# Kernel optimization log

Measured on AMD Instinct MI355X. Metric: run time of the kernel, lower is better.

Reference implementation:

```python
"""One inference step (prompt group + sample group) of a hybrid gated-parallel decoder trunk.

Per layer (post-norm, DeepNorm residual scaling, adaLN conditioning on c):
  x <- LN1(alpha*x + 0.5*g1*SwiGLU_1(x*(1+s1)+b1))            (macaron half-step FFN)
  u  = x*(1+s2)+b2
  x <- LN2(alpha*x + g2*W_out(sig(gA)*P_A(RG-LRU branch) + sig(gB)*P_B(chunk-gMLP branch)))
  x <- LN3(alpha*x + 0.5*g3*SwiGLU_2(x*(1+s3)+b3))            (macaron half-step FFN)
The two token mixers read the same modulated input u through ONE combined input projection
whose columns are split into [rnn_x | rnn_gate | gmlp_u | gmlp_v | gate_A | gate_B].

Inputs:
  x_prompt   (BATCH, SEQ, D_MODEL)          positions 0..SEQ-1
  x_sample   (DEC_BATCH, DEC_SEQ, D_MODEL)  positions PAST_LEN..PAST_LEN+DEC_SEQ-1
  state_conv (DEPTH, DEC_BATCH, CONV_W-1, D_RNN)  last 3 conv-input rows of the RG-LRU branch
  state_h    (DEPTH, DEC_BATCH, D_RNN)            RG-LRU hidden state after PAST_LEN tokens
  c_prompt   (BATCH, D_MODEL), c_sample (DEC_BATCH, D_MODEL)  conditioning vectors
  weights (leading DEPTH axis).
Outputs (tuple):
  y_prompt        (BATCH, SEQ, D_MODEL)
  y_sample        (DEC_BATCH, DEC_SEQ, D_MODEL)
  new_conv_prompt (DEPTH, BATCH, CONV_W-1, D_RNN)
  new_h_prompt    (DEPTH, BATCH, D_RNN)
  new_conv_sample (DEPTH, DEC_BATCH, CONV_W-1, D_RNN)
  new_h_sample    (DEPTH, DEC_BATCH, D_RNN)
  new_v_sample    (DEPTH, DEC_BATCH, DEC_SEQ, D_GMLP)  normalised v rows of the new chunk
"""
import jax, jax.numpy as jnp
from jax import lax

D_MODEL = 2048
BATCH = 4
SEQ = 2048
DEPTH = 1
DEC_BATCH = 128
DEC_SEQ = 4

D_RNN = D_MODEL // 2
RNN_BLOCKS = 16
RNN_BW = D_RNN // RNN_BLOCKS
CONV_W = 4
LRU_C = 8.0
D_GMLP = D_MODEL // 2
CHUNK = 128
GMLP_GROUPS = 8
GMLP_GW = D_GMLP // GMLP_GROUPS
D_FF = 5632
ALPHA = (2.0 * DEPTH) ** 0.25
BETA = (8.0 * DEPTH) ** -0.25
LN_EPS = 1e-5
N_MOD = 9
IN_COLS = 2 * D_RNN + 2 * D_GMLP + 2 * D_MODEL


def layer_norm(x, g, b):
    xf = x.astype(jnp.float32)
    mu = jnp.mean(xf, axis=-1, keepdims=True)
    var = jnp.mean(jnp.square(xf - mu), axis=-1, keepdims=True)
    y = (xf - mu) * lax.rsqrt(var + LN_EPS)
    return (y * g.astype(jnp.float32) + b.astype(jnp.float32)).astype(x.dtype)


def swiglu(u, w_gu, w_down):
    gv = u @ w_gu
    g, v = jnp.split(gv, 2, axis=-1)
    return (jax.nn.silu(g) * v) @ w_down


def causal_conv(xpad, w, b):
    T = xpad.shape[1] - CONV_W + 1
    out = b
    for k in range(CONV_W):
        out = out + xpad[:, k:k + T] * w[k]
    return out


def rg_lru(x, h0, wa, ba, wx, bx, lam, reset_first):
    B, T, _ = x.shape
    f32 = jnp.float32
    xf = x.astype(f32)
    xb = xf.reshape(B, T, RNN_BLOCKS, RNN_BW)
    r = jax.nn.sigmoid(jnp.einsum('btnd,nde->btne', xb, wa.astype(f32)).reshape(B, T, D_RNN) + ba.astype(f32))
    i = jax.nn.sigmoid(jnp.einsum('btnd,nde->btne', xb, wx.astype(f32)).reshape(B, T, D_RNN) + bx.astype(f32))
    log_a = -LRU_C * r * jax.nn.softplus(-lam.astype(f32))
    a = jnp.exp(log_a)
    mult = jnp.sqrt(-jnp.expm1(2.0 * log_a))
    if reset_first:
        mult = jnp.where((jnp.arange(T) == 0)[None, :, None], 1.0, mult)
    bt = mult * i * xf

    def step(h, ab):
        a_t, b_t = ab
        h = a_t * h + b_t
        return h, h

    hT, ys = lax.scan(step, h0.astype(f32), (jnp.swapaxes(a, 0, 1), jnp.swapaxes(bt, 0, 1)))
    return jnp.swapaxes(ys, 0, 1), hT


def chunk_spatial_mix(v, w_s, b_s):
    B, T, _ = v.shape
    n = min(T, CHUNK)
    mask = jnp.tril(jnp.ones((n, n), dtype=bool))
    w = jnp.where(mask[None], w_s[:, :n, :n], 0.0)
    vb = v.reshape(B, T // n, n, GMLP_GROUPS, GMLP_GW)
    s = jnp.einsum('gts,bcsgd->bctgd', w, vb) + jnp.transpose(b_s[:, :n])[None, None, :, :, None]
    return s.reshape(B, T, D_GMLP)


def token_mixing(u, conv_buf, h0, reset_first, p):
    proj = u @ p['w_in']
    o1 = D_RNN
    o2 = o1 + D_RNN
    o3 = o2 + D_GMLP
    o4 = o3 + D_GMLP
    o5 = o4 + D_MODEL
    xr, gr, gu, gv, ga, gb = (proj[..., :o1], proj[..., o1:o2], proj[..., o2:o3],
                              proj[..., o3:o4], proj[..., o4:o5], proj[..., o5:])
    xpad = jnp.concatenate([conv_buf.astype(xr.dtype), xr], axis=1)
    new_buf = xpad[:, -(CONV_W - 1):]
    xc = causal_conv(xpad, p['conv_w'], p['conv_b'])
    y_lru, hT = rg_lru(xc, h0, p['lru_wa'], p['lru_ba'], p['lru_wx'], p['lru_bx'], p['lru_lambda'], reset_first)
    y_a = (y_lru.astype(u.dtype) * jax.nn.gelu(gr)) @ p['w_pa']
    vn = layer_norm(gv, p['gmlp_ln_g'], p['gmlp_ln_b'])
    s = chunk_spatial_mix(vn, p['gmlp_ws'], p['gmlp_bs'])
    y_b = (gu * s) @ p['w_pb']
    m = jax.nn.sigmoid(ga) * y_a + jax.nn.sigmoid(gb) * y_b
    return m @ p['w_out'], new_buf, hT.astype(u.dtype), vn


def decoder_layer(x, c, conv_buf, h0, reset_first, p):
    mod = jax.nn.silu(c) @ p['w_ada'] + p['b_ada']
    mod = mod.reshape(c.shape[0], 1, N_MOD, D_MODEL)
    sh1, sc1, g1, sh2, sc2, g2, sh3, sc3, g3 = [mod[:, :, k] for k in range(N_MOD)]
    ln_g, ln_b = p['ln_g'], p['ln_b']
    u = x * (1.0 + sc1) + sh1
    x = layer_norm(ALPHA * x + 0.5 * g1 * swiglu(u, p['ffn1_w_gu'], p['ffn1_w_down']), ln_g[0], ln_b[0])
    u = x * (1.0 + sc2) + sh2
    mix, new_buf, hT, vn = token_mixing(u, conv_buf, h0, reset_first, p)
    x = layer_norm(ALPHA * x + g2 * mix, ln_g[1], ln_b[1])
    u = x * (1.0 + sc3) + sh3
    x = layer_norm(ALPHA * x + 0.5 * g3 * swiglu(u, p['ffn2_w_gu'], p['ffn2_w_down']), ln_g[2], ln_b[2])
    return x, new_buf, hT, vn


def setup_inputs(seed: int = 0) -> dict:
    key = jax.random.key(seed)
    ks = jax.random.split(key, 32)
    f32 = jnp.float32
    L = DEPTH

    def nrm(k, shape, scale):
        return jax.random.normal(k, shape, f32) * scale

    a8 = jax.random.uniform(ks[20], (L, D_RNN), f32, 0.9, 0.999)
    a = a8 ** (1.0 / LRU_C)
    lam = jnp.log(a) - jnp.log1p(-a)
    return {
        'x_prompt': nrm(ks[0], (BATCH, SEQ, D_MODEL), 1.0),
        'x_sample': nrm(ks[1], (DEC_BATCH, DEC_SEQ, D_MODEL), 1.0),
        'state_conv': nrm(ks[2], (L, DEC_BATCH, CONV_W - 1, D_RNN), 1.0),
        'state_h': nrm(ks[3], (L, DEC_BATCH, D_RNN), 0.5),
        'c_prompt': nrm(ks[4], (BATCH, D_MODEL), 1.0),
        'c_sample': nrm(ks[5], (DEC_BATCH, D_MODEL), 1.0),
        'w_ada': nrm(ks[6], (L, D_MODEL, N_MOD * D_MODEL), 0.5 * D_MODEL ** -0.5),
        'b_ada': nrm(ks[7], (L, N_MOD * D_MODEL), 0.02),
        'ffn1_w_gu': nrm(ks[8], (L, D_MODEL, 2 * D_FF), D_MODEL ** -0.5),
        'ffn1_w_down': nrm(ks[9], (L, D_FF, D_MODEL), BETA * D_FF ** -0.5),
        'ffn2_w_gu': nrm(ks[10], (L, D_MODEL, 2 * D_FF), D_MODEL ** -0.5),
        'ffn2_w_down': nrm(ks[11], (L, D_FF, D_MODEL), BETA * D_FF ** -0.5),
        'w_in': nrm(ks[12], (L, D_MODEL, IN_COLS), D_MODEL ** -0.5),
        'conv_w': nrm(ks[13], (L, CONV_W, D_RNN), CONV_W ** -0.5),
        'conv_b': nrm(ks[14], (L, D_RNN), 0.02),
        'lru_wa': nrm(ks[15], (L, RNN_BLOCKS, RNN_BW, RNN_BW), RNN_BW ** -0.5),
        'lru_ba': nrm(ks[16], (L, D_RNN), 0.02),
        'lru_wx': nrm(ks[17], (L, RNN_BLOCKS, RNN_BW, RNN_BW), RNN_BW ** -0.5),
        'lru_bx': nrm(ks[18], (L, D_RNN), 0.02),
        'lru_lambda': lam,
        'gmlp_ln_g': 1.0 + nrm(ks[21], (L, D_GMLP), 0.02),
        'gmlp_ln_b': nrm(ks[22], (L, D_GMLP), 0.02),
        'gmlp_ws': nrm(ks[23], (L, GMLP_GROUPS, CHUNK, CHUNK), CHUNK ** -0.5),
        'gmlp_bs': 1.0 + nrm(ks[24], (L, GMLP_GROUPS, CHUNK), 0.1),
        'w_pa': nrm(ks[25], (L, D_RNN, D_MODEL), D_RNN ** -0.5),
        'w_pb': nrm(ks[26], (L, D_GMLP, D_MODEL), D_GMLP ** -0.5),
        'w_out': nrm(ks[27], (L, D_MODEL, D_MODEL), BETA * D_MODEL ** -0.5),
        'ln_g': 1.0 + nrm(ks[28], (L, 3, D_MODEL), 0.02),
        'ln_b': nrm(ks[29], (L, 3, D_MODEL), 0.02),
    }


def reference(x_prompt, x_sample, state_conv, state_h, c_prompt, c_sample,
              w_ada, b_ada, ffn1_w_gu, ffn1_w_down, ffn2_w_gu, ffn2_w_down,
              w_in, conv_w, conv_b, lru_wa, lru_ba, lru_wx, lru_bx, lru_lambda,
              gmlp_ln_g, gmlp_ln_b, gmlp_ws, gmlp_bs, w_pa, w_pb, w_out, ln_g, ln_b):
    yp, ys = x_prompt, x_sample
    bp = x_prompt.shape[0]
    conv_p, h_p, conv_s, h_s, v_s = [], [], [], [], []
    for l in range(DEPTH):
        p = {
            'w_ada': w_ada[l], 'b_ada': b_ada[l],
            'ffn1_w_gu': ffn1_w_gu[l], 'ffn1_w_down': ffn1_w_down[l],
            'ffn2_w_gu': ffn2_w_gu[l], 'ffn2_w_down': ffn2_w_down[l],
            'w_in': w_in[l], 'conv_w': conv_w[l], 'conv_b': conv_b[l],
            'lru_wa': lru_wa[l], 'lru_ba': lru_ba[l], 'lru_wx': lru_wx[l], 'lru_bx': lru_bx[l],
            'lru_lambda': lru_lambda[l],
            'gmlp_ln_g': gmlp_ln_g[l], 'gmlp_ln_b': gmlp_ln_b[l],
            'gmlp_ws': gmlp_ws[l], 'gmlp_bs': gmlp_bs[l],
            'w_pa': w_pa[l], 'w_pb': w_pb[l], 'w_out': w_out[l],
            'ln_g': ln_g[l], 'ln_b': ln_b[l],
        }
        zero_buf = jnp.zeros((bp, CONV_W - 1, D_RNN), x_prompt.dtype)
        zero_h = jnp.zeros((bp, D_RNN), jnp.float32)
        yp, cbp, hbp, _ = decoder_layer(yp, c_prompt, zero_buf, zero_h, True, p)
        ys, cbs, hbs, vns = decoder_layer(ys, c_sample, state_conv[l], state_h[l], False, p)
        conv_p.append(cbp)
        h_p.append(hbp)
        conv_s.append(cbs)
        h_s.append(hbs)
        v_s.append(vns)
    return (yp, ys, jnp.stack(conv_p), jnp.stack(h_p), jnp.stack(conv_s), jnp.stack(h_s), jnp.stack(v_s))
```

## Files before the change

kernel.hip:

```cpp
#include <hip/hip_runtime.h>
#include <hip/hip_cooperative_groups.h>
#include <cstdio>
#include <cstdint>
namespace cg = cooperative_groups;

#define REPEAT_PH -1
#ifndef ONE_LAUNCH
#define ONE_LAUNCH 1
#endif

#define LAS __attribute__((address_space(3)))
typedef unsigned short bf16_t;
typedef short bf16x8 __attribute__((ext_vector_type(8)));
typedef float f32x4 __attribute__((ext_vector_type(4)));
typedef float f32x2 __attribute__((ext_vector_type(2)));
typedef unsigned u32x4 __attribute__((ext_vector_type(4)));
typedef unsigned u32x2 __attribute__((ext_vector_type(2)));

constexpr int DM = 2048, NP = 8192, NS = 512, MR = NP + NS, DFF = 5632, DR = 1024, INC = 8192, NMOD = 9 * DM;
constexpr int SEQ = 2048, NSEG = 32, SEGL = 64;
constexpr float ALPHA = 1.189207115002721f;
constexpr float LN_EPS = 1e-5f;
constexpr int NWAVES = 8;

constexpr size_t MiB = 1u << 20;
constexpr size_t OFF_W1GU = 1 * MiB, OFF_W1D = 45 * MiB, OFF_W2GU = 67 * MiB, OFF_W2D = 111 * MiB, OFF_WIN = 133 * MiB, OFF_WPAB = 165 * MiB, OFF_WOUT = 173 * MiB;
constexpr size_t OFF_WLRU = 181 * MiB, OFF_SC = 182 * MiB, OFF_MOD = 183 * MiB, OFF_U = 201 * MiB, OFF_YAB = 235 * MiB, OFF_X = 269 * MiB, OFF_HP = 337 * MiB, OFF_WADA = 473 * MiB;
constexpr size_t OFF_HL = OFF_WADA, OFF_PP = OFF_WADA + 32 * MiB, OFF_SEG = OFF_WADA + 64 * MiB, WS_END = 545 * MiB;

constexpr size_t O_Y = 0, O_CP = 17825792, O_HP = 17838080, O_CS = 17842176, O_HS = 18235392, O_VS = 18366464;

constexpr int LDS_BYTES = 131072 + 1024;

__device__ __forceinline__ unsigned f2bf(float f) { unsigned u = __builtin_bit_cast(unsigned, f); return (u + 0x7fffu + ((u >> 16) & 1u)) >> 16; }
__device__ __forceinline__ unsigned pk2(float lo, float hi) { return f2bf(lo) | (f2bf(hi) << 16); }
__device__ __forceinline__ float bflo(unsigned w) { return __builtin_bit_cast(float, w << 16); }
__device__ __forceinline__ float bfhi(unsigned w) { return __builtin_bit_cast(float, w & 0xffff0000u); }
__device__ __forceinline__ float bf2f(bf16_t b) { return __builtin_bit_cast(float, ((unsigned)b) << 16); }
__device__ __forceinline__ float wave_sum(float v) {
#pragma unroll
    for (int o = 1; o < 64; o <<= 1) v += __shfl_xor(v, o);
    return v;
}
__device__ __forceinline__ float sigmoid_fast(float x) { return __builtin_amdgcn_rcpf(1.0f + __expf(-x)); }
__device__ __forceinline__ float gelu_tanh(float x) { const float z = 0.7978845608028654f * (x + 0.044715f * x * x * x); return x * sigmoid_fast(2.0f * z); }
__device__ __forceinline__ int modrow(int r) { return r < NP ? (r >> 11) : 4 + ((r - NP) >> 2); }
#define LDS_WAIT() asm volatile("s_waitcnt lgkmcnt(0)" ::: "memory")

namespace pg8 {
constexpr int BM = 256, BK = 64, HALF = 128, HTB = HALF * BK * 2, STAGE_BYTES = 8 * HTB, NXCD = 8, WGM = 8;
__host__ __device__ __forceinline__ int lds_byte(int r, int c) { const int st = (r >> 4) * 2 + (c >> 5), rr = r & 15, cc = c & 31, ob = rr * 64 + cc * 2; return st * 1024 + (ob ^ (((ob >> 9) & 1) << 5)); }
__host__ __device__ __forceinline__ void stage_rc(int b, int& R, int& C) { const int st = b / 1024, sb = b % 1024, swz = sb ^ (((sb >> 9) & 1) << 5); R = (st >> 1) * 16 + swz / 64; C = (st & 1) * 32 + (swz % 64) / 2; }
__host__ __device__ __forceinline__ int perm32(int rho) { const int n = rho >> 4, i = rho & 15; return 8 * (i >> 2) + 4 * n + (i & 3); }

struct Unit { const char* a; const char* b; int nt, pm, pn, ks; };
struct Gemm { int lda, ldb; };

struct TileSched {
    const char* A; const char* Bt; size_t tA, tB;
    int nM, nN, nt, nwg, G, c, s_pm0, s_nM, s_splits, s_nt;
    __device__ void init(const bf16_t* A_, const bf16_t* Bt_, int lda, int ldb, int M, int N, int K, int G_, int c_) {
        A = (const char*)A_; Bt = (const char*)Bt_; tA = (size_t)BM * lda * 2; tB = (size_t)BM * ldb * 2; nM = M / BM; nN = N / BM; nt = K / BK; nwg = nM * nN; G = G_; c = c_; s_pm0 = 0; s_nM = 0; s_splits = 0; s_nt = 0; }
    __device__ bool next(int i, Unit& u) const {
        long L = (long)i * G + c;
        if (L < nwg) {
            int wgid = (int)L; { const int q = nwg / NXCD, r = nwg % NXCD, xcd = wgid % NXCD, off = wgid / NXCD; wgid = (xcd < r ? xcd * (q + 1) : r * (q + 1) + (xcd - r) * q) + off; }
            const int nig = WGM * nN, gid = wgid / nig, fm = gid * WGM, gsz = (nM - fm) < WGM ? (nM - fm) : WGM;
            u.pm = fm + ((wgid % nig) % gsz); u.pn = (wgid % nig) / gsz; u.nt = nt; u.ks = -1;
            u.a = A + (size_t)u.pm * tA; u.b = Bt + (size_t)u.pn * tB; return true; }
        L -= nwg; const int per = s_nM * nN;
        if (L >= (long)per * s_splits) return false;
        const int ks = (int)L / per, rem = (int)L % per;
        u.pm = s_pm0 + rem % s_nM; u.pn = rem / s_nM; u.nt = s_nt; u.ks = ks;
        u.a = A + (size_t)u.pm * tA + (size_t)ks * s_nt * (BK * 2); u.b = Bt + (size_t)u.pn * tB + (size_t)ks * s_nt * (BK * 2); return true;
    }
};

__device__ __forceinline__ unsigned cvt_pk_bf16(float lo, float hi) { unsigned r; asm volatile("v_cvt_pk_bf16_f32 %0, %1, %2" : "=v"(r) : "v"(lo), "v"(hi)); return r; }

struct EpiF32 {
    static constexpr bool PERM = false, HAS_MID = false;
    float* C; int ldc; const float* bias;
    __device__ __forceinline__ void mid(f32x4 (&acc)[2][2][4][2], const Unit& u, int wr, int wc, int fr, int fq) const {}
    __device__ __forceinline__ void operator()(const f32x4 (&acc)[2][2][4][2], const Unit& u, int wr, int wc, int fr, int fq) const {
        const int row0 = u.pm * BM + wr * 64 + fr, col0 = u.pn * BM + wc * 32 + 4 * fq;
// ... 163 lines not shown
    PG8_STAGE(PG8_SB(0, 0), cB, voffB); PG8_STAGE(PG8_SB(0, 1), cB + hB, voffB); PG8_STAGE(PG8_SA(0, 0), cA, voffA); PG8_STAGE(PG8_SA(0, 1), cA + hA, voffA);
    if (wr == 1) PG8_BAR;
    PG8_WAIT_V(2); PG8_BAR;
    PG8_STAGE(PG8_SB(1, 0), cB + kstep, voffB); PG8_STAGE(PG8_SA(1, 0), cA + kstep, voffA); PG8_STAGE(PG8_SB(1, 1), cB + hB + kstep, voffB);
    PG8_WAIT_V(6); PG8_BAR;
    for (;;) {
        const bool has_next = S.next(ui + 1, nxt);
        const char* nA = has_next ? nxt.a : cA; const char* nB = has_next ? nxt.b : cB;
        const int nt = cur.nt, tmid = nt >> 1;
        for (int t = 0; t < nt; t += 2) {
            const bool last = (t == nt - 2);
            const char* a1 = cA + (size_t)(t + 1) * kstep;
            const char* a2 = last ? nA : cA + (size_t)(t + 2) * kstep; const char* b2 = last ? nB : cB + (size_t)(t + 2) * kstep;
            const char* a3 = a2 + kstep; const char* b3 = b2 + kstep;
            if constexpr (Epi::HAS_MID) { if (t == tmid) E.mid(acc, cur, wr, wc, fr, fq); }
            PG8_LDB(B0, 0, 0); PG8_LDB(B1, 0, 1); PG8_SCHED; PG8_LDA(At, 0, 0); PG8_STAGE(PG8_SA(1, 1), a1 + hA, voffA);
            PG8_WAIT_V(8); PG8_WAIT_L(0); PG8_BAR; PG8_MMA(0, 0, At, B0); PG8_MMA(0, 1, At, B1); PG8_BAR; PG8_SCHED;
            PG8_LDA(At, 0, 1); PG8_STAGE(PG8_SB(0, 0), b2, voffB); PG8_STAGE(PG8_SB(0, 1), b2 + hB, voffB); PG8_STAGE(PG8_SA(0, 0), a2, voffA);
            PG8_WAIT_V(8); PG8_WAIT_L(0); PG8_BAR; PG8_MMA(1, 0, At, B0); PG8_MMA(1, 1, At, B1); PG8_BAR; PG8_SCHED;
            PG8_LDB(B0, 1, 0); PG8_LDB(B1, 1, 1); PG8_SCHED; PG8_LDA(At, 1, 0); PG8_STAGE(PG8_SA(0, 1), a2 + hA, voffA);
            PG8_WAIT_V(8); PG8_WAIT_L(0); PG8_BAR; PG8_MMA(0, 0, At, B0); PG8_MMA(0, 1, At, B1); PG8_BAR; PG8_SCHED;
            PG8_LDA(At, 1, 1); PG8_STAGE(PG8_SB(1, 0), b3, voffB); PG8_STAGE(PG8_SB(1, 1), b3 + hB, voffB); PG8_STAGE(PG8_SA(1, 0), a3, voffA);
            PG8_WAIT_V(8); PG8_WAIT_L(0); PG8_BAR; PG8_MMA(1, 0, At, B0); PG8_MMA(1, 1, At, B1); PG8_BAR; PG8_SCHED;
        }
        if (wr == 0) PG8_BAR;
        E(acc, cur, wr, wc, fr, fq);
        if (!has_next) break;
#pragma unroll
        for (int a = 0; a < 2; ++a)
#pragma unroll
            for (int b = 0; b < 2; ++b)
#pragma unroll
                for (int m = 0; m < 4; ++m)
#pragma unroll
                    for (int n = 0; n < 2; ++n) acc[a][b][m][n] = (f32x4){0.f, 0.f, 0.f, 0.f};
        cur = nxt; cA = nA; cB = nB; ++ui;
        if (wr == 1) PG8_BAR;
    }
    PG8_WAIT_V(0);
    PG8_BAR;
#undef PG8_SA
#undef PG8_SB
#undef PG8_STAGE
#undef PG8_LDA
#undef PG8_LDB
#undef PG8_MMA
#undef PG8_WAIT_V
#undef PG8_WAIT_L
#undef PG8_BAR
#undef PG8_SCHED
}
}

struct Args { const float* in[29]; float* out; unsigned char* ws; int ph_lo, ph_hi; };
enum { I_XP = 0, I_XS, I_SCONV, I_SH, I_CP, I_CS, I_WADA, I_BADA, I_F1GU, I_F1D, I_F2GU, I_F2D, I_WIN, I_CONVW, I_CONVB, I_LWA, I_LBA, I_LWX, I_LBX, I_LAM, I_GLNG, I_GLNB, I_GWS, I_GBS, I_WPA, I_WPB, I_WOUT, I_LNG, I_LNB };
constexpr int NPHASE = 15;

__device__ __forceinline__ void transpose_item(const float* W, int N, bf16_t* WT, int ldd, int koff, int mode, LAS float* scr, int item, int lane) {
    const int nblk = N / 32, kb = item / nblk, nb = item % nblk, k0 = 64 * kb, n0 = 32 * nb;
#pragma unroll 8
    for (int i = 0; i < 32; ++i) { const int kk = 2 * i + (lane >> 5); scr[kk * 33 + (lane & 31)] = W[(size_t)(k0 + kk) * N + n0 + (lane & 31)]; }
    LDS_WAIT(); asm volatile("" ::: "memory");
    int d0 = n0;
    if (mode == 1) { const int half = n0 >= DFF ? 1 : 0, jj = n0 - half * DFF; d0 = 256 * (jj >> 7) + 128 * half + (jj & 127); }
    const int c = lane & 7;
#pragma unroll
    for (int j = 0; j < 4; ++j) { const int n = (lane >> 3) + 8 * j; const LAS float* s = scr + (8 * c) * 33 + n;
        u32x4 o; o.x = pk2(s[0 * 33], s[1 * 33]); o.y = pk2(s[2 * 33], s[3 * 33]); o.z = pk2(s[4 * 33], s[5 * 33]); o.w = pk2(s[6 * 33], s[7 * 33]);
        *(u32x4*)(WT + (size_t)(d0 + n) * ldd + koff + k0 + 8 * c) = o; }
    LDS_WAIT(); asm volatile("" ::: "memory");
}


template <int MODE> __device__ __forceinline__ void lru_item(const Args& args, const bf16_t* PROJ, const bf16_t* WLRU, bf16_t* YAB, float* SEGA, float* SEGH, float* out, LAS unsigned char* wl, int it, int lane) {
    const int n = it & 15, e = lane, ch = n * 64 + e, fr = lane & 15, fq = lane >> 4;
    int b = 0, seg = 0, row0, b0 = 0;
    if (MODE == 2) { b0 = (it >> 4) * 4; row0 = NP + b0 * 4; } else { const int idx = it >> 4; b = idx >> 5; seg = idx & 31; row0 = b * SEQ + seg * SEGL; }
    LAS bf16_t* XA = (LAS bf16_t*)wl; LAS float* PR = (LAS float*)(wl + 2304); LAS float* PI = (LAS float*)(wl + 6400);
    bf16x8 wfa[4][2], wfx[4][2];
#pragma unroll
    for (int et = 0; et < 4; ++et)
#pragma unroll
        for (int kc = 0; kc < 2; ++kc) { wfa[et][kc] = *(const bf16x8*)(WLRU + ((size_t)(n * 64 + 16 * et + fr)) * 64 + 32 * kc + 8 * fq); wfx[et][kc] = *(const bf16x8*)(WLRU + ((size_t)((16 + n) * 64 + 16 * et + fr)) * 64 + 32 * kc + 8 * fq); }
    const float cw0 = args.in[I_CONVW][ch], cw1 = args.in[I_CONVW][DR + ch], cw2 = args.in[I_CONVW][2 * DR + ch], cw3 = args.in[I_CONVW][3 * DR + ch], cbv = args.in[I_CONVB][ch];
    const float ba = args.in[I_LBA][ch], bxv = args.in[I_LBX][ch];
    const float sp8 = -8.0f * log1pf(expf(-args.in[I_LAM][ch]));
    float x1 = 0.f, x2 = 0.f, x3 = 0.f, h = 0.f, P = 1.f;
    if (MODE != 2 && seg > 0) { x1 = bf2f(PROJ[(size_t)(row0 - 1) * INC + ch]); x2 = bf2f(PROJ[(size_t)(row0 - 2) * INC + ch]); x3 = bf2f(PROJ[(size_t)(row0 - 3) * INC + ch]); }
    if (MODE == 1) {
        for (int s0 = 0; s0 < seg; s0 += 8) { float av[8], hv[8];
#pragma unroll
            for (int j = 0; j < 8; ++j) { const int s = s0 + j < seg ? s0 + j : seg - 1; av[j] = SEGA[(size_t)(b * NSEG + s) * DR + ch]; hv[j] = SEGH[(size_t)(b * NSEG + s) * DR + ch]; }
#pragma unroll
            for (int j = 0; j < 8; ++j) if (s0 + j < seg) h = av[j] * h + hv[j]; }
    }
    constexpr int NTILE = MODE == 2 ? 1 : 4;
    bf16_t xn[16], gn[16];
#pragma unroll
    for (int t = 0; t < 16; ++t) { const size_t row = (size_t)(row0 + t); xn[t] = PROJ[row * INC + ch]; if (MODE != 0) gn[t] = PROJ[row * INC + DR + ch]; }
    for (int tile = 0; tile < NTILE; ++tile) {
        float xv[16], grv[16], xc[16];
#pragma unroll
        for (int t = 0; t < 16; ++t) { xv[t] = bf2f(xn[t]); if (MODE != 0) grv[t] = bf2f(gn[t]); }
        if (tile + 1 < NTILE) {
#pragma unroll
            for (int t = 0; t < 16; ++t) { const size_t row = (size_t)(row0 + (tile + 1) * 16 + t); xn[t] = PROJ[row * INC + ch]; if (MODE != 0) gn[t] = PROJ[row * INC + DR + ch]; } }
// ... 52 lines not shown
        if constexpr (KIND == 0) {
            LAS float* scr = (LAS float*)(lds + wave * 16384);
            constexpr int I_ADA = 32 * (NMOD / 32), I_GU = 32 * (2 * DFF / 32), I_D = (DFF / 64) * (DM / 32), I_IN = 32 * (INC / 32), I_PA = (DR / 64) * (DM / 32), I_OUT = 32 * (DM / 32);
            constexpr int NIT = I_ADA + 2 * I_GU + 2 * I_D + I_IN + 2 * I_PA + I_OUT;
            for (int it = gw; it < NIT; it += NGW) {
                int r = it;
                if (r < I_ADA) { transpose_item(args.in[I_WADA], NMOD, WADA, DM, 0, 0, scr, r, lane); continue; } r -= I_ADA;
                if (r < I_GU) { transpose_item(args.in[I_F1GU], 2 * DFF, W1GU, DM, 0, 1, scr, r, lane); continue; } r -= I_GU;
                if (r < I_D) { transpose_item(args.in[I_F1D], DM, W1D, DFF, 0, 0, scr, r, lane); continue; } r -= I_D;
                if (r < I_IN) { transpose_item(args.in[I_WIN], INC, WIN, DM, 0, 0, scr, r, lane); continue; } r -= I_IN;
                if (r < I_PA) { transpose_item(args.in[I_WPA], DM, WPAB, DM, 0, 0, scr, r, lane); continue; } r -= I_PA;
                if (r < I_PA) { transpose_item(args.in[I_WPB], DM, WPAB, DM, DR, 0, scr, r, lane); continue; } r -= I_PA;
                if (r < I_OUT) { transpose_item(args.in[I_WOUT], DM, WOUT, DM, 0, 0, scr, r, lane); continue; } r -= I_OUT;
                if (r < I_GU) { transpose_item(args.in[I_F2GU], 2 * DFF, W2GU, DM, 0, 1, scr, r, lane); continue; } r -= I_GU;
                transpose_item(args.in[I_F2D], DM, W2D, DFF, 0, 0, scr, r, lane);
            }
            for (int i = bx * 512 + tid; i < 256 * DM / 2; i += G * 512) { const int row = i / (DM / 2), c2 = (i % (DM / 2)) * 2;
                float v0 = 0.f, v1 = 0.f;
                if (row < 132) { const float* cp = row < 4 ? args.in[I_CP] + (size_t)row * DM : args.in[I_CS] + (size_t)(row - 4) * DM; const float a = cp[c2], b = cp[c2 + 1]; v0 = a / (1.0f + expf(-a)); v1 = b / (1.0f + expf(-b)); }
                ((unsigned*)SC)[i] = pk2(v0, v1); }
            for (int i = bx * 512 + tid; i < 2 * 16 * 64 * 64; i += G * 512) { const int gate = i >> 16, n = (i >> 12) & 15, e = (i >> 6) & 63, d = i & 63;
                ((bf16_t*)(ws + OFF_WLRU))[i] = (bf16_t)f2bf(args.in[gate ? I_LWX : I_LWA][(size_t)n * 4096 + d * 64 + e]); }
        }
        if constexpr (KIND == 1) {
            pg8::Gemm g{DM, DM}; pg8::TileSched S; S.init(SC, WADA, DM, DM, 256, NMOD, DM, G, bx);
            pg8::EpiF32 E{MOD, NMOD, args.in[I_BADA]};
            pg8::gemm_phase<pg8::EpiF32, pg8::TileSched>(lds, g, S, E);
        }
        if constexpr (KIND == 2) {
            for (int r = gw; r < MR; r += NGW) {
                const float* xr = r < NP ? args.in[I_XP] + (size_t)r * DM : args.in[I_XS] + (size_t)(r - NP) * DM;
                const float* md = MOD + (size_t)modrow(r) * NMOD;
#pragma unroll
                for (int j = 0; j < 8; ++j) { const int c = lane * 4 + 256 * j; const f32x4 x = *(const f32x4*)(xr + c), sh = *(const f32x4*)(md + c), sc = *(const f32x4*)(md + DM + c);
                    const f32x4 u = x * (1.0f + sc) + sh; u32x2 w; w.x = pk2(u[0], u[1]); w.y = pk2(u[2], u[3]); *(u32x2*)(U + (size_t)r * DM + c) = w; }
            }
        }
        if constexpr (KIND == 3) {
            pg8::Gemm g{DM, DM}; pg8::TileSched S; S.init(U, ph == 3 ? W1GU : W2GU, DM, DM, MR, 2 * DFF, DM, G, bx);
            pg8::EpiSwiglu E{HP};
            pg8::gemm_phase<pg8::EpiSwiglu, pg8::TileSched>(lds, g, S, E);
        }
        if constexpr (KIND == 4) {
            const int Kd = ph == 10 ? DM : DFF;
            pg8::Gemm g{Kd, Kd}; pg8::TileSched S; S.init(ph == 10 ? U : HP, ph == 4 ? W1D : (ph == 10 ? WOUT : W2D), Kd, Kd, NP, DM, Kd, G, bx);
            S.s_pm0 = NP / 256; S.s_nM = NS / 256; S.s_splits = ph == 10 ? 8 : 11; S.s_nt = ph == 10 ? 4 : 8;
            pg8::EpiResid E{ph == 4 ? args.in[I_XP] : X, ph == 4 ? args.in[I_XS] : X + (size_t)NP * DM, X, MOD, ph == 4 ? 2 : (ph == 10 ? 5 : 8), ph == 10 ? 1.0f : 0.5f, (float*)(ws + OFF_WADA)};
            pg8::gemm_phase<pg8::EpiResid, pg8::TileSched>(lds, g, S, E);
        }
        if constexpr (KIND == 5) {
            const int li = ph == 5 ? 0 : (ph == 11 ? 1 : 2);
            const float* lg = args.in[I_LNG] + li * DM; const float* lb = args.in[I_LNB] + li * DM;
            float* dst = ph == 14 ? out + O_Y : X;
            for (int r = gw; r < MR; r += NGW) {
                const float* xr = X + (size_t)r * DM; f32x4 v[8]; float s = 0.f;
                if (r < NP) {
#pragma unroll
                    for (int j = 0; j < 8; ++j) v[j] = *(const f32x4*)(xr + lane * 4 + 256 * j);
                } else {
                    const float* xsrc = li == 0 ? args.in[I_XS] + (size_t)(r - NP) * DM : xr;
                    const float* gt = MOD + (size_t)modrow(r) * NMOD + (3 * li + 2) * DM; const float coef = li == 1 ? 1.0f : 0.5f; const int nsl = li == 1 ? 8 : 11;
                    const float* pt = (const float*)(ws + OFF_WADA) + (size_t)(r - NP) * DM;
#pragma unroll
                    for (int j = 0; j < 8; ++j) { const int c = lane * 4 + 256 * j; f32x4 a = *(const f32x4*)(pt + c);
                        for (int k = 1; k < nsl; ++k) a += *(const f32x4*)(pt + (size_t)k * NS * DM + c);
                        v[j] = *(const f32x4*)(xsrc + c) * ALPHA + *(const f32x4*)(gt + c) * coef * a; }
                }
#pragma unroll
                for (int j = 0; j < 8; ++j) s += (v[j][0] + v[j][1]) + (v[j][2] + v[j][3]);
                const float mean = wave_sum(s) * (1.0f / DM); float q = 0.f;
#pragma unroll
                for (int j = 0; j < 8; ++j) { v[j] = v[j] - mean; q += (v[j][0] * v[j][0] + v[j][1] * v[j][1]) + (v[j][2] * v[j][2] + v[j][3] * v[j][3]); }
                const float rstd = 1.0f / sqrtf(wave_sum(q) * (1.0f / DM) + LN_EPS);
                const float* md = MOD + (size_t)modrow(r) * NMOD + (3 * (li + 1)) * DM;
#pragma unroll
                for (int j = 0; j < 8; ++j) { const int c = lane * 4 + 256 * j; const f32x4 y = v[j] * rstd * *(const f32x4*)(lg + c) + *(const f32x4*)(lb + c);
                    *(f32x4*)(dst + (size_t)r * DM + c) = y;
                    if (ph != 14) { const f32x4 sh = *(const f32x4*)(md + c), sc = *(const f32x4*)(md + DM + c); const f32x4 u = y * (1.0f + sc) + sh; u32x2 w; w.x = pk2(u[0], u[1]); w.y = pk2(u[2], u[3]); *(u32x2*)(U + (size_t)r * DM + c) = w; } }
            }
        }
        if constexpr (KIND == 6) {
            pg8::Gemm g{DM, DM}; pg8::TileSched S; S.init(U, WIN, DM, DM, MR, INC, DM, G, bx);
            pg8::EpiBf16 E{HP, INC};
            pg8::gemm_phase<pg8::EpiBf16, pg8::TileSched>(lds, g, S, E);
        }
        if constexpr (KIND == 7) {
            const bf16_t* PROJ = HP; const bf16_t* WLRU = (const bf16_t*)(ws + OFF_WLRU);
            for (int it = gw; it < 2048; it += NGW) lru_item<0>(args, PROJ, WLRU, YAB, SEGA, SEGH, out, lds + wave * 10496, it, lane);
            for (int it = (gw * 4) % NGW + (gw * 4) / NGW; it < 512; it += NGW) lru_item<2>(args, PROJ, WLRU, YAB, SEGA, SEGH, out, lds + wave * 10496, it, lane);
            __syncthreads();
            {
                LAS bf16_t* VN = (LAS bf16_t*)lds;
                LAS bf16_t* WT = (LAS bf16_t*)(lds + 34816);
                LAS float* st = (LAS float*)(lds + 69632);
                const float* lg = args.in[I_GLNG]; const float* lb = args.in[I_GLNB];
                const int fr = lane & 15, fq = lane >> 4;
                int g_loaded = -1;
                for (int it = bx; it < 512; it += G) {
                    const int g = it & 7, pc = it >> 3, b = pc >> 4, c = pc & 15, row0 = b * SEQ + c * 128;
                    __syncthreads();
                    if (g != g_loaded) { g_loaded = g;
                        for (int i = tid; i < 128 * 32; i += 512) { const int t = i >> 5, s4 = (i & 31) * 4; const f32x4 w = *(const f32x4*)(args.in[I_GWS] + (size_t)g * 16384 + t * 128 + s4);
                            u32x2 o; o.x = pk2(s4 + 0 <= t ? w[0] : 0.f, s4 + 1 <= t ? w[1] : 0.f); o.y = pk2(s4 + 2 <= t ? w[2] : 0.f, s4 + 3 <= t ? w[3] : 0.f); *(LAS u32x2*)(WT + t * 136 + s4) = o; } }
                    for (int k0 = 0; k0 < 16; k0 += 8) { u32x4 p0[8], p1[8];
#pragma unroll
                        for (int k = 0; k < 8; ++k) { const bf16_t* gvp = PROJ + (size_t)(row0 + wave * 16 + k0 + k) * INC + 3072; p0[k] = *(const u32x4*)(gvp + lane * 8); p1[k] = *(const u32x4*)(gvp + 512 + lane * 8); }
                        float s[8], q[8];
#pragma unroll
                        for (int k = 0; k < 8; ++k) { s[k] = 0.f; q[k] = 0.f;
#pragma unroll
                            for (int j = 0; j < 4; ++j) { const float a0 = bflo(p0[k][j]), a1 = bfhi(p0[k][j]), a2 = bflo(p1[k][j]), a3 = bfhi(p1[k][j]); s[k] += (a0 + a1) + (a2 + a3); q[k] += (a0 * a0 + a1 * a1) + (a2 * a2 + a3 * a3); } }
#pragma unroll
                        for (int o = 1; o < 64; o <<= 1) {
#pragma unroll
                            for (int k = 0; k < 8; ++k) { s[k] += __shfl_xor(s[k], o); q[k] += __shfl_xor(q[k], o); } }
#pragma unroll
                        for (int k = 0; k < 8; ++k) { const int tt = wave * 16 + k0 + k; const float mean = s[k] * (1.0f / DR), var = fmaxf(q[k] * (1.0f / DR) - mean * mean, 0.f);
                            if (lane == 0) { st[tt * 2] = mean; st[tt * 2 + 1] = 1.0f / sqrtf(var + LN_EPS); } } }
                    __syncthreads();
#pragma unroll
                    for (int i = 0; i < 4; ++i) { const int task = tid + 512 * i, s = task >> 4, dc = task & 15, chn = g * 128 + dc * 8;
                        const u32x4 p = *(const u32x4*)(PROJ + (size_t)(row0 + s) * INC + 3072 + chn); const float mean = st[s * 2], rstd = st[s * 2 + 1];
                        const f32x4 g0 = *(const f32x4*)(lg + chn), g1 = *(const f32x4*)(lg + chn + 4), b0v = *(const f32x4*)(lb + chn), b1v = *(const f32x4*)(lb + chn + 4);
                        u32x4 o; o.x = pk2((bflo(p[0]) - mean) * rstd * g0[0] + b0v[0], (bfhi(p[0]) - mean) * rstd * g0[1] + b0v[1]); o.y = pk2((bflo(p[1]) - mean) * rstd * g0[2] + b0v[2], (bfhi(p[1]) - mean) * rstd * g0[3] + b0v[3]);
                        o.z = pk2((bflo(p[2]) - mean) * rstd * g1[0] + b1v[0], (bfhi(p[2]) - mean) * rstd * g1[1] + b1v[1]); o.w = pk2((bflo(p[3]) - mean) * rstd * g1[2] + b1v[2], (bfhi(p[3]) - mean) * rstd * g1[3] + b1v[3]);
                        *(LAS u32x4*)(VN + s * 136 + dc * 8) = o; }
                    __syncthreads();
                    bf16x8 vf[4];
#pragma unroll
// ... 10 lines not shown
                        u32x2 o; o.x = pk2(bflo(gu.x) * (acc[0] + bsv), bfhi(gu.x) * (acc[1] + bsv)); o.y = pk2(bflo(gu.y) * (acc[2] + bsv), bfhi(gu.y) * (acc[3] + bsv));
                        *(u32x2*)(YAB + row * DM + DR + col) = o; }
                }
            }
            for (int bg = gw; bg < 128; bg += NGW) {
                float vnv[4][16];
#pragma unroll
                for (int t = 0; t < 4; ++t) { const bf16_t* gvp = PROJ + (size_t)(NP + bg * 4 + t) * INC + 3072;
                    const u32x4 p0 = *(const u32x4*)(gvp + lane * 8), p1 = *(const u32x4*)(gvp + 512 + lane * 8);
#pragma unroll
                    for (int q = 0; q < 4; ++q) { vnv[t][2 * q] = bflo(p0[q]); vnv[t][2 * q + 1] = bfhi(p0[q]); vnv[t][8 + 2 * q] = bflo(p1[q]); vnv[t][8 + 2 * q + 1] = bfhi(p1[q]); }
                    float s = 0.f;
#pragma unroll
                    for (int q = 0; q < 16; ++q) s += vnv[t][q];
                    const float mean = wave_sum(s) * (1.0f / DR); float qq = 0.f;
#pragma unroll
                    for (int q = 0; q < 16; ++q) { const float d = vnv[t][q] - mean; qq += d * d; }
                    const float rstd = 1.0f / sqrtf(wave_sum(qq) * (1.0f / DR) + LN_EPS);
#pragma unroll
                    for (int q = 0; q < 16; ++q) { const int chn = (q >> 3) * 512 + lane * 8 + (q & 7); vnv[t][q] = (vnv[t][q] - mean) * rstd * args.in[I_GLNG][chn] + args.in[I_GLNB][chn]; }
                    float* vo = out + O_VS + (size_t)(bg * 4 + t) * DR;
#pragma unroll
                    for (int j = 0; j < 2; ++j) { *(f32x4*)(vo + j * 512 + lane * 8) = (f32x4){vnv[t][j * 8 + 0], vnv[t][j * 8 + 1], vnv[t][j * 8 + 2], vnv[t][j * 8 + 3]};
                        *(f32x4*)(vo + j * 512 + lane * 8 + 4) = (f32x4){vnv[t][j * 8 + 4], vnv[t][j * 8 + 5], vnv[t][j * 8 + 6], vnv[t][j * 8 + 7]}; }
                }
#pragma unroll
                for (int j = 0; j < 2; ++j) { const int g = (lane >> 4) + 4 * j; const float* wg = args.in[I_GWS] + (size_t)g * 16384; const float* bsg = args.in[I_GBS] + g * 128;
#pragma unroll
                    for (int t = 0; t < 4; ++t) { const size_t row = (size_t)NP + bg * 4 + t; const u32x4 gu = *(const u32x4*)(PROJ + row * INC + 2048 + j * 512 + lane * 8); float o[8];
#pragma unroll
                        for (int q = 0; q < 8; ++q) { float acc = bsg[t];
#pragma unroll
                            for (int s = 0; s < 4; ++s) if (s <= t) acc += wg[t * 128 + s] * vnv[s][j * 8 + q];
                            const float guv = (q & 1) ? bfhi(gu[q >> 1]) : bflo(gu[q >> 1]); o[q] = guv * acc; }
                        u32x4 w; w.x = pk2(o[0], o[1]); w.y = pk2(o[2], o[3]); w.z = pk2(o[4], o[5]); w.w = pk2(o[6], o[7]);
                        *(u32x4*)(YAB + row * DM + DR + j * 512 + lane * 8) = w; } }
            }
        }
        if constexpr (KIND == 8) {
            const bf16_t* PROJ = HP; const bf16_t* WLRU = (const bf16_t*)(ws + OFF_WLRU);
            for (int it = gw; it < 2048; it += NGW) lru_item<1>(args, PROJ, WLRU, YAB, SEGA, SEGH, out, lds + wave * 10496, it, lane);
        }
        if constexpr (KIND == 9) {
            pg8::Gemm g{DM, DM}; pg8::TileSched S; S.init(YAB, WPAB, DM, DM, MR, DM, DM, G, bx);
            pg8::EpiMerge E{HP, U};
            pg8::gemm_phase<pg8::EpiMerge, pg8::TileSched>(lds, g, S, E);
        }
}

__global__ void __launch_bounds__(NWAVES * 64, 2) fwd(Args args) {
    extern __shared__ __attribute__((aligned(16))) unsigned char lds_raw[];
    LAS unsigned char* lds = (LAS unsigned char*)lds_raw;
    cg::grid_group grid = cg::this_grid();
    for (int ph_ = args.ph_lo; ph_ < args.ph_hi + (REPEAT_PH >= 0 ? 1 : 0); ++ph_) {
        const int ph = (REPEAT_PH >= 0 && ph_ > REPEAT_PH) ? ph_ - 1 : ph_;
        switch (ph) {
        case 0: phase_body<0>(args, ph, lds); break;
        case 1: phase_body<1>(args, ph, lds); break;
        case 2: phase_body<2>(args, ph, lds); break;
        case 3: case 12: phase_body<3>(args, ph, lds); break;
        case 4: case 10: case 13: phase_body<4>(args, ph, lds); break;
        case 5: case 11: case 14: phase_body<5>(args, ph, lds); break;
        case 6: phase_body<6>(args, ph, lds); break;
        case 7: phase_body<7>(args, ph, lds); break;
        case 8: phase_body<8>(args, ph, lds); break;
        case 9: phase_body<9>(args, ph, lds); break;
        default: break;
        }
        if (ph_ + 1 < args.ph_hi + (REPEAT_PH >= 0 ? 1 : 0)) grid.sync();
    }
}


#ifdef DIAG_KINDS
template <int KIND> __global__ void __launch_bounds__(NWAVES * 64, 2) diag(Args args) {
    extern __shared__ __attribute__((aligned(16))) unsigned char lds_raw[];
    phase_body<KIND>(args, args.ph_lo, (LAS unsigned char*)lds_raw);
}
template __global__ void diag<0>(Args); template __global__ void diag<1>(Args); template __global__ void diag<2>(Args); template __global__ void diag<3>(Args); template __global__ void diag<4>(Args);
template __global__ void diag<5>(Args); template __global__ void diag<6>(Args); template __global__ void diag<7>(Args); template __global__ void diag<8>(Args); template __global__ void diag<9>(Args);
#endif
extern "C" void kernel_launch(void* const* d_in, const int* in_sizes, int n_in, void* d_out, int out_size, void* d_ws, size_t ws_size, hipStream_t stream) {
    static int grid = 0;
    if (grid == 0) {
        if (n_in != 29 || ws_size < WS_END) { fprintf(stderr, "kernel_launch: need 29 inputs and %zu bytes of ws; got %d, %zu\n", (size_t)WS_END, n_in, ws_size); grid = -1; return; }
        int dev = 0, cus = 0, per_cu = 0;
        hipGetDevice(&dev); hipDeviceGetAttribute(&cus, hipDeviceAttributeMultiprocessorCount, dev);
        if (hipFuncSetAttribute((const void*)fwd, hipFuncAttributeMaxDynamicSharedMemorySize, LDS_BYTES) != hipSuccess) { fprintf(stderr, "kernel_launch: hipFuncSetAttribute failed\n"); grid = -1; return; }
        if (hipOccupancyMaxActiveBlocksPerMultiprocessor(&per_cu, (const void*)fwd, NWAVES * 64, LDS_BYTES) != hipSuccess || per_cu < 1) { fprintf(stderr, "kernel_launch: occupancy query says %d\n", per_cu); per_cu = 1; }
        (void)hipGetLastError();
        grid = cus;
    }
    if (grid < 0) return;
    Args a{};
    for (int i = 0; i < 29; ++i) a.in[i] = (const float*)d_in[i];
    a.out = (float*)d_out; a.ws = (unsigned char*)d_ws;
#if ONE_LAUNCH
    a.ph_lo = 0; a.ph_hi = NPHASE;
    { void* kargs[] = {&a}; hipError_t e = hipLaunchCooperativeKernel((const void*)fwd, dim3(grid), dim3(NWAVES * 64), kargs, LDS_BYTES, stream);
      if (e != hipSuccess) fprintf(stderr, "cooperative launch failed: %s (grid %d)\n", hipGetErrorString(e), grid); }
#else
    for (int ph = 0; ph < NPHASE; ++ph) { a.ph_lo = ph; a.ph_hi = ph + 1; void* kargs[] = {&a};
        hipError_t e = hipLaunchCooperativeKernel((const void*)fwd, dim3(grid), dim3(NWAVES * 64), kargs, LDS_BYTES, stream);
        if (e != hipSuccess) { fprintf(stderr, "cooperative launch %d failed: %s (grid %d)\n", ph, hipGetErrorString(e), grid); break; } }
#endif
}
```

Before: 2.341 ms.

## Replace grid.sync with hierarchical per-XCD atomic barrier and prefetch LN rows

Replaces cooperative-groups grid.sync between phases with a two-level barrier: workgroups first sync through per-XCD counters, then one leader per XCD syncs at a top counter. Barrier words live at the start of the workspace and are zeroed by a memset before each launch. The aim is to cut cross-die atomic traffic and barrier latency over the 15 phase transitions. The LayerNorm phase also preloads gamma/beta into registers, prefetches the next prompt row, and unrolls the slab summation by a compile-time count. The barrier relies on spin loops with timeouts and on hand-written fences, so its memory-ordering correctness and the extra memset launch are risks.

```diff
diff --git a/kernel.hip b/kernel.hip
--- a/kernel.hip
+++ b/kernel.hip
@@ -30,7 +30,7 @@
 
 constexpr size_t O_Y = 0, O_CP = 17825792, O_HP = 17838080, O_CS = 17842176, O_HS = 18235392, O_VS = 18366464;
 
-constexpr int LDS_BYTES = 131072 + 1024;
+constexpr int LDS_BYTES = 131072 + 1024 + 64;
 
 __device__ __forceinline__ unsigned f2bf(float f) { unsigned u = __builtin_bit_cast(unsigned, f); return (u + 0x7fffu + ((u >> 16) & 1u)) >> 16; }
 __device__ __forceinline__ unsigned pk2(float lo, float hi) { return f2bf(lo) | (f2bf(hi) << 16); }
@@ -300,6 +300,68 @@
 }
 }
 
+
+#define XB_TMO      128
+#define XB_XCNT(j)  (256  + 64 * (j))
+#define XB_XSUB(j)  (1280 + 64 * (j))
+#define XB_XGEN(j)  (2304 + 64 * (j))
+#define XB_TOP      3328
+#define XB_TOPGEN   3392
+#define XCD_BAR_WORDS 3456
+#define XB_SPIN_CAP (1u << 18)
+__device__ __forceinline__ unsigned xb_ld(unsigned* p)              { return __hip_atomic_load(p, __ATOMIC_RELAXED, __HIP_MEMORY_SCOPE_AGENT); }
+__device__ __forceinline__ unsigned xb_add(unsigned* p, unsigned v) { return __hip_atomic_fetch_add(p, v, __ATOMIC_RELAXED, __HIP_MEMORY_SCOPE_AGENT); }
+__device__ __forceinline__ unsigned xb_xcc_id() { return (unsigned)__builtin_amdgcn_s_getreg((3 << 11) | 20) & 0xFu; }
+#define XB_SPIN(cond, bar) do { unsigned _sp = 0; while (cond) { __builtin_amdgcn_s_sleep(1); \
+    if ((++_sp & 255u) == 0u) { if (xb_ld(&(bar)[XB_TMO])) break; if (_sp > XB_SPIN_CAP) { atomicAdd(&(bar)[XB_TMO], 1u); break; } } } } while (0)
+struct XcdBarrier { unsigned* bar; unsigned x; volatile LAS unsigned* st; };
+__device__ __forceinline__ XcdBarrier xcd_barrier_post(unsigned* bar, volatile LAS unsigned* st) {
+    XcdBarrier b; b.bar = bar; b.x = xb_xcc_id(); b.st = st;
+    if (threadIdx.x == 0) (void)xb_add(&bar[XB_XCNT(b.x)], 1u);
+    return b;
+}
+__device__ __forceinline__ void xcd_barrier_complete(unsigned* bar, unsigned x, unsigned& nloc, unsigned& nx) {
+    const unsigned G = gridDim.x * gridDim.y * gridDim.z;
+    unsigned sum, cnt, mine, sp = 0u;
+    for (;;) {
+        sum = 0u; cnt = 0u; mine = 0u;
+#pragma unroll
+        for (unsigned j = 0; j < 16; ++j) { const unsigned c = xb_ld(&bar[XB_XCNT(j)]); sum += c; cnt += (c > 0u) ? 1u : 0u; mine = (j == x) ? c : mine; }
+        if (sum == G) break;
+        __builtin_amdgcn_s_sleep(1);
+        if ((++sp & 255u) == 0u) { if (xb_ld(&bar[XB_TMO])) break; if (sp > XB_SPIN_CAP) { atomicAdd(&bar[XB_TMO], 1u); break; } }
+    }
+    nloc = mine > 0u ? mine : 1u; nx = cnt > 0u ? cnt : 1u;
+}
+__device__ __forceinline__ void xcd_barrier(const XcdBarrier& b) {
+    asm volatile("s_waitcnt vmcnt(0)" ::: "memory");
+    __syncthreads();
+    if (threadIdx.x == 0) {
+        unsigned* bar = b.bar;
+        __builtin_amdgcn_s_waitcnt(0);
+        unsigned nloc = b.st[0], nx = b.st[1];
+        if (nloc == 0u) { xcd_barrier_complete(bar, b.x, nloc, nx); b.st[0] = nloc; b.st[1] = nx; }
+        const unsigned old = xb_add(&bar[XB_XSUB(b.x)], 1u);
+        const unsigned gen = old / nloc;
+        if (old + 1u == (gen + 1u) * nloc) {
+            __builtin_amdgcn_fence(__ATOMIC_RELEASE, "agent");
+            asm volatile("s_waitcnt vmcnt(0)" ::: "memory");
+            const unsigned og = xb_add(&bar[XB_TOP], 1u);
+            const unsigned tg = og / nx;
+            if (og + 1u == (tg + 1u) * nx) xb_add(&bar[XB_TOPGEN], 1u);
+            else XB_SPIN(xb_ld(&bar[XB_TOPGEN]) == tg, bar);
+            __builtin_amdgcn_fence(__ATOMIC_ACQUIRE, "agent");
+            xb_add(&bar[XB_XGEN(b.x)], 1u);
+            asm volatile("s_waitcnt vmcnt(0)" ::: "memory");
+        } else {
+            XB_SPIN(xb_ld(&bar[XB_XGEN(b.x)]) == gen, bar);
+            __builtin_amdgcn_fence(__ATOMIC_ACQUIRE, "agent");
+            asm volatile("s_waitcnt vmcnt(0)" ::: "memory");
+        }
+    }
+    __syncthreads();
+}
+
 struct Args { const float* in[29]; float* out; unsigned char* ws; int ph_lo, ph_hi; };
 enum { I_XP = 0, I_XS, I_SCONV, I_SH, I_CP, I_CS, I_WADA, I_BADA, I_F1GU, I_F1D, I_F2GU, I_F2D, I_WIN, I_CONVW, I_CONVB, I_LWA, I_LBA, I_LWX, I_LBX, I_LAM, I_GLNG, I_GLNB, I_GWS, I_GBS, I_WPA, I_WPB, I_WOUT, I_LNG, I_LNB };
 constexpr int NPHASE = 15;
@@ -458,20 +520,32 @@
             const int li = ph == 5 ? 0 : (ph == 11 ? 1 : 2);
             const float* lg = args.in[I_LNG] + li * DM; const float* lb = args.in[I_LNB] + li * DM;
             float* dst = ph == 14 ? out + O_Y : X;
-            for (int r = gw; r < MR; r += NGW) {
-                const float* xr = X + (size_t)r * DM; f32x4 v[8]; float s = 0.f;
+            f32x4 lgv[8], lbv[8], nx[8];
+#pragma unroll
+            for (int j = 0; j < 8; ++j) { lgv[j] = *(const f32x4*)(lg + lane * 4 + 256 * j); lbv[j] = *(const f32x4*)(lb + lane * 4 + 256 * j); }
+            int r = gw;
+            if (r < NP) {
+#pragma unroll
+                for (int j = 0; j < 8; ++j) nx[j] = *(const f32x4*)(X + (size_t)r * DM + lane * 4 + 256 * j); }
+            for (; r < MR; r += NGW) {
+                f32x4 v[8]; float s = 0.f;
                 if (r < NP) {
 #pragma unroll
-                    for (int j = 0; j < 8; ++j) v[j] = *(const f32x4*)(xr + lane * 4 + 256 * j);
+                    for (int j = 0; j < 8; ++j) v[j] = nx[j];
                 } else {
-                    const float* xsrc = li == 0 ? args.in[I_XS] + (size_t)(r - NP) * DM : xr;
-                    const float* gt = MOD + (size_t)modrow(r) * NMOD + (3 * li + 2) * DM; const float coef = li == 1 ? 1.0f : 0.5f; const int nsl = li == 1 ? 8 : 11;
+                    const float* xsrc = li == 0 ? args.in[I_XS] + (size_t)(r - NP) * DM : X + (size_t)r * DM;
+                    const float* gt = MOD + (size_t)modrow(r) * NMOD + (3 * li + 2) * DM; const float coef = li == 1 ? 1.0f : 0.5f;
                     const float* pt = (const float*)(ws + OFF_WADA) + (size_t)(r - NP) * DM;
-#pragma unroll
-                    for (int j = 0; j < 8; ++j) { const int c = lane * 4 + 256 * j; f32x4 a = *(const f32x4*)(pt + c);
-                        for (int k = 1; k < nsl; ++k) a += *(const f32x4*)(pt + (size_t)k * NS * DM + c);
+#define SUMSLABS(NSL) _Pragma("unroll") for (int j = 0; j < 8; ++j) { const int c = lane * 4 + 256 * j; f32x4 a = *(const f32x4*)(pt + c); \
+                        _Pragma("unroll") for (int k = 1; k < NSL; ++k) a += *(const f32x4*)(pt + (size_t)k * NS * DM + c); \
                         v[j] = *(const f32x4*)(xsrc + c) * ALPHA + *(const f32x4*)(gt + c) * coef * a; }
+                    if (li == 1) { SUMSLABS(8) } else { SUMSLABS(11) }
+#undef SUMSLABS
                 }
+                const int rn = r + NGW;
+                if (rn < NP) {
+#pragma unroll
+                    for (int j = 0; j < 8; ++j) nx[j] = *(const f32x4*)(X + (size_t)rn * DM + lane * 4 + 256 * j); }
 #pragma unroll
                 for (int j = 0; j < 8; ++j) s += (v[j][0] + v[j][1]) + (v[j][2] + v[j][3]);
                 const float mean = wave_sum(s) * (1.0f / DM); float q = 0.f;
@@ -480,7 +554,7 @@
                 const float rstd = 1.0f / sqrtf(wave_sum(q) * (1.0f / DM) + LN_EPS);
                 const float* md = MOD + (size_t)modrow(r) * NMOD + (3 * (li + 1)) * DM;
 #pragma unroll
-                for (int j = 0; j < 8; ++j) { const int c = lane * 4 + 256 * j; const f32x4 y = v[j] * rstd * *(const f32x4*)(lg + c) + *(const f32x4*)(lb + c);
+                for (int j = 0; j < 8; ++j) { const int c = lane * 4 + 256 * j; const f32x4 y = v[j] * rstd * lgv[j] + lbv[j];
                     *(f32x4*)(dst + (size_t)r * DM + c) = y;
                     if (ph != 14) { const f32x4 sh = *(const f32x4*)(md + c), sc = *(const f32x4*)(md + DM + c); const f32x4 u = y * (1.0f + sc) + sh; u32x2 w; w.x = pk2(u[0], u[1]); w.y = pk2(u[2], u[3]); *(u32x2*)(U + (size_t)r * DM + c) = w; } }
             }
@@ -597,6 +671,11 @@
     extern __shared__ __attribute__((aligned(16))) unsigned char lds_raw[];
     LAS unsigned char* lds = (LAS unsigned char*)lds_raw;
     cg::grid_group grid = cg::this_grid();
+    if (args.ph_hi > 1000) grid.sync();
+    volatile LAS unsigned* bst = (volatile LAS unsigned*)(lds + 131072 + 1024);
+    if (threadIdx.x < 16) bst[threadIdx.x] = 0u;
+    __syncthreads();
+    XcdBarrier bar = xcd_barrier_post((unsigned*)args.ws, bst);
     for (int ph_ = args.ph_lo; ph_ < args.ph_hi + (REPEAT_PH >= 0 ? 1 : 0); ++ph_) {
         const int ph = (REPEAT_PH >= 0 && ph_ > REPEAT_PH) ? ph_ - 1 : ph_;
         switch (ph) {
@@ -612,7 +691,7 @@
         case 9: phase_body<9>(args, ph, lds); break;
         default: break;
         }
-        if (ph_ + 1 < args.ph_hi + (REPEAT_PH >= 0 ? 1 : 0)) grid.sync();
+        if (ph_ + 1 < args.ph_hi + (REPEAT_PH >= 0 ? 1 : 0)) xcd_barrier(bar);
     }
 }
 
@@ -642,6 +721,7 @@
     a.out = (float*)d_out; a.ws = (unsigned char*)d_ws;
 #if ONE_LAUNCH
     a.ph_lo = 0; a.ph_hi = NPHASE;
+    if (hipMemsetAsync(d_ws, 0, 16384, stream) != hipSuccess) { fprintf(stderr, "kernel_launch: memset of barrier words failed\n"); return; }
     { void* kargs[] = {&a}; hipError_t e = hipLaunchCooperativeKernel((const void*)fwd, dim3(grid), dim3(NWAVES * 64), kargs, LDS_BYTES, stream);
       if (e != hipSuccess) fprintf(stderr, "cooperative launch failed: %s (grid %d)\n", hipGetErrorString(e), grid); }
 #else
```

Result: faster. 2.011 ms (-14.1%).
